# Performance work log

Hardware: AMD Instinct MI355X
Metric: run time of the kernel (lower is better)

## Reference

```python
import math
import jax, jax.numpy as jnp
from jax import lax

D_MODEL = 1024
BATCH = 32
SEQ = 256
DEPTH = 4
DEC_BATCH = 4
DEC_SEQ = 1024

GRID_W = 64
N_MIXERS = 3
N_SSM_LAYERS = (DEPTH + 2) // 3
N_GMLP_LAYERS = (DEPTH + 1) // 3
N_CONV_LAYERS = DEPTH // 3

SSM_WIDTH = D_MODEL
SSM_GROUP = 16
SSM_GROUPS = SSM_WIDTH // SSM_GROUP
SSM_STATE = 64
N_DIR = 2
DT_MIN = 1e-3
DT_MAX = 1e-1

GMLP_WIDTH = 2 * D_MODEL
GMLP_CHUNK = 128
GMLP_GROUP_DIM = 128
GMLP_GROUPS = GMLP_WIDTH // GMLP_GROUP_DIM

CONV_WIDTH = 3
FFN_HIDDEN = 4 * D_MODEL
N_MOD = 6
EPS = 1e-6


def rms_norm(x, g):
    xf = x.astype(jnp.float32)
    y = xf * lax.rsqrt(jnp.mean(xf * xf, axis=-1, keepdims=True) + EPS)
    return (y * g.astype(jnp.float32)).astype(x.dtype)


def layer_norm_plain(x):
    xf = x.astype(jnp.float32)
    mu = jnp.mean(xf, axis=-1, keepdims=True)
    xc = xf - mu
    return (xc * lax.rsqrt(jnp.mean(xc * xc, axis=-1, keepdims=True) + EPS)).astype(x.dtype)


def adaln(cond, w, b):
    m = jax.nn.silu(cond) @ w + b
    return jnp.split(m[:, None, :], N_MOD, axis=-1)


def modulate(h, shift, scale):
    return h * (1.0 + scale) + shift


def grid_pos_embed(n_tokens):
    rows = n_tokens // GRID_W
    t = jnp.arange(rows * GRID_W)
    r = (t // GRID_W).astype(jnp.float32)
    col = (t % GRID_W).astype(jnp.float32)
    quarter = D_MODEL // 4
    freq = 1.0 / (10000.0 ** (jnp.arange(quarter, dtype=jnp.float32) / quarter))
    ar = r[:, None] * freq
    ac = col[:, None] * freq
    return jnp.concatenate([jnp.sin(ar), jnp.cos(ar), jnp.sin(ac), jnp.cos(ac)], axis=-1)


def cmul(ar, ai, br, bi):
    return ar * br - ai * bi, ar * bi + ai * br


def _scan_combine(e1, e2):
    a1r, a1i, b1r, b1i = e1
    a2r, a2i, b2r, b2i = e2
    ar, ai = cmul(a2r, a2i, a1r, a1i)
    br, bi = cmul(a2r, a2i, b1r, b1i)
    return ar, ai, br + b2r, bi + b2i


def zoh(lam_re, lam_im, log_dt, b_re, b_im):
    dt = jnp.exp(log_dt.astype(jnp.float32))[..., None]
    lr = lam_re.astype(jnp.float32)
    li = lam_im.astype(jnp.float32)
    mag = jnp.exp(lr * dt)
    ab_re = mag * jnp.cos(li * dt)
    ab_im = mag * jnp.sin(li * dt)
    den = lr * lr + li * li
    nr, ni = cmul(ab_re - 1.0, ab_im, lr, -li)
    f_re, f_im = nr / den, ni / den
    bb_re, bb_im = cmul(f_re[..., None], f_im[..., None], b_re.astype(jnp.float32), b_im.astype(jnp.float32))
    return ab_re, ab_im, bb_re, bb_im


def ssm_mixer(h, w_in, lam_re, lam_im, log_dt, b_re, b_im, c_re, c_im, d_skip, w_out, h0_re, h0_im):
    bsz, length, _ = h.shape
    u = (h @ w_in).astype(jnp.float32)
    ug = u.reshape(bsz, length, SSM_GROUPS, SSM_GROUP)
    ab_re, ab_im, bb_re, bb_im = zoh(lam_re, lam_im, log_dt, b_re, b_im)
    bu_re = jnp.einsum('blgp,kgnp->kblgn', ug, bb_re)
    bu_im = jnp.einsum('blgp,kgnp->kblgn', ug, bb_im)
    y = d_skip.astype(jnp.float32) * u
    states = []
    for k, rev in ((0, False), (1, True)):
        a_re = jnp.broadcast_to(ab_re[k][None, None], bu_re[k].shape)
        a_im = jnp.broadcast_to(ab_im[k][None, None], bu_im[k].shape)
        acr, aci, sr, si = lax.associative_scan(_scan_combine, (a_re, a_im, bu_re[k], bu_im[k]), reverse=rev, axis=1)
        if h0_re is not None:
            pr, pim = cmul(acr, aci, h0_re[:, k][:, None].astype(jnp.float32), h0_im[:, k][:, None].astype(jnp.float32))
            sr, si = sr + pr, si + pim
        yk = (jnp.einsum('blgn,gpn->blgp', sr, c_re[k].astype(jnp.float32))
              - jnp.einsum('blgn,gpn->blgp', si, c_im[k].astype(jnp.float32)))
        y = y + yk.reshape(bsz, length, SSM_WIDTH)
        states.append((sr, si))
    z = jax.nn.gelu(y.astype(h.dtype))
    a, g = jnp.split(z @ w_out, 2, axis=-1)
    return a * jax.nn.sigmoid(g), states[0], states[1]


def gmlp_mixer(h, w_in, w_s, b_s, w_out):
    bsz, length, _ = h.shape
    z = jax.nn.gelu(h @ w_in)
    u, v = jnp.split(z, 2, axis=-1)
    v = layer_norm_plain(v)
    vc = v.reshape(bsz, length // GMLP_CHUNK, GMLP_CHUNK, GMLP_GROUPS, GMLP_GROUP_DIM)
    s = jnp.einsum('gpq,bcqgd->bcpgd', w_s, vc) + b_s.T[None, None, :, :, None]
    return (u * s.reshape(bsz, length, GMLP_WIDTH)) @ w_out


def conv_mixer(h, w_in, conv_w, w_out):
    gb, gc, xh = jnp.split(h @ w_in, 3, axis=-1)
    y = lax.conv_general_dilated(gc * xh, conv_w[:, None, :], window_strides=(1,),
                                 padding=((CONV_WIDTH // 2, CONV_WIDTH // 2),),
                                 dimension_numbers=('NWC', 'WIO', 'NWC'),
                                 feature_group_count=D_MODEL)
    return (gb * y) @ w_out


def sqrelu_ffn(h, w1, w2):
    return jnp.square(jax.nn.relu(h @ w1)) @ w2


def setup_inputs(seed: int = 0) -> dict:
    key = jax.random.key(seed)
    ks = jax.random.split(key, 32)
    f32 = jnp.float32

    def nrm(k, shape, scale):
        return jax.random.normal(k, shape, f32) * scale

    n_idx = jnp.arange(SSM_STATE, dtype=f32)
    ssm_shape = (N_SSM_LAYERS, N_DIR, SSM_GROUPS, SSM_STATE)
    return {
        "x_prompt": nrm(ks[0], (BATCH, SEQ, D_MODEL), 1.0),
        "x_sample": nrm(ks[1], (DEC_BATCH, DEC_SEQ, D_MODEL), 1.0),
        "state_ssm_re": nrm(ks[2], (DEC_BATCH, N_SSM_LAYERS, N_DIR, SSM_GROUPS, SSM_STATE), 0.05),
        "state_ssm_im": nrm(ks[3], (DEC_BATCH, N_SSM_LAYERS, N_DIR, SSM_GROUPS, SSM_STATE), 0.05),
        "c": nrm(ks[4], (DEC_BATCH, D_MODEL), 1.0),
        "c_ctx": nrm(ks[5], (D_MODEL,), 1.0),
        "w_mod": nrm(ks[6], (DEPTH, D_MODEL, N_MOD * D_MODEL), 0.5 * D_MODEL ** -0.5),
        "b_mod": nrm(ks[7], (DEPTH, N_MOD * D_MODEL), 0.01),
        "g_mix": 1.0 + nrm(ks[8], (DEPTH, D_MODEL), 0.02),
        "g_ffn": 1.0 + nrm(ks[9], (DEPTH, D_MODEL), 0.02),
        "ffn_w1": nrm(ks[10], (DEPTH, D_MODEL, FFN_HIDDEN), D_MODEL ** -0.5),
        "ffn_w2": nrm(ks[11], (DEPTH, FFN_HIDDEN, D_MODEL), FFN_HIDDEN ** -0.5),
        "ssm_w_in": nrm(ks[12], (N_SSM_LAYERS, D_MODEL, SSM_WIDTH), D_MODEL ** -0.5),
        "ssm_lam_re": -0.5 + nrm(ks[13], ssm_shape, 0.01),
        "ssm_lam_im": math.pi * n_idx + nrm(ks[14], ssm_shape, 0.01),
        "ssm_log_dt": jax.random.uniform(ks[15], (N_SSM_LAYERS, N_DIR, SSM_GROUPS), f32,
                                         minval=math.log(DT_MIN), maxval=math.log(DT_MAX)),
        "ssm_b_re": nrm(ks[16], ssm_shape + (SSM_GROUP,), (2.0 * SSM_GROUP) ** -0.5),
        "ssm_b_im": nrm(ks[17], ssm_shape + (SSM_GROUP,), (2.0 * SSM_GROUP) ** -0.5),
        "ssm_c_re": nrm(ks[18], (N_SSM_LAYERS, N_DIR, SSM_GROUPS, SSM_GROUP, SSM_STATE), (2.0 * SSM_STATE) ** -0.5),
        "ssm_c_im": nrm(ks[19], (N_SSM_LAYERS, N_DIR, SSM_GROUPS, SSM_GROUP, SSM_STATE), (2.0 * SSM_STATE) ** -0.5),
        "ssm_d": nrm(ks[20], (N_SSM_LAYERS, SSM_WIDTH), 1.0),
        "ssm_w_out": nrm(ks[21], (N_SSM_LAYERS, SSM_WIDTH, 2 * D_MODEL), SSM_WIDTH ** -0.5),
        "gmlp_w_in": nrm(ks[22], (N_GMLP_LAYERS, D_MODEL, 2 * GMLP_WIDTH), D_MODEL ** -0.5),
        "gmlp_w_s": nrm(ks[23], (N_GMLP_LAYERS, GMLP_GROUPS, GMLP_CHUNK, GMLP_CHUNK), GMLP_CHUNK ** -0.5),
        "gmlp_b_s": 1.0 + nrm(ks[24], (N_GMLP_LAYERS, GMLP_GROUPS, GMLP_CHUNK), 0.02),
        "gmlp_w_out": nrm(ks[25], (N_GMLP_LAYERS, GMLP_WIDTH, D_MODEL), GMLP_WIDTH ** -0.5),
        "conv_w_in": nrm(ks[26], (N_CONV_LAYERS, D_MODEL, 3 * D_MODEL), D_MODEL ** -0.5),
        "conv_w": nrm(ks[27], (N_CONV_LAYERS, CONV_WIDTH, D_MODEL), CONV_WIDTH ** -0.5),
        "conv_w_out": nrm(ks[28], (N_CONV_LAYERS, D_MODEL, D_MODEL), D_MODEL ** -0.5),
        "g_final": 1.0 + nrm(ks[29], (D_MODEL,), 0.02),
    }


def reference(x_prompt, x_sample, state_ssm_re, state_ssm_im, c, c_ctx, w_mod, b_mod, g_mix, g_ffn,
              ffn_w1, ffn_w2, ssm_w_in, ssm_lam_re, ssm_lam_im, ssm_log_dt, ssm_b_re, ssm_b_im,
              ssm_c_re, ssm_c_im, ssm_d, ssm_w_out, gmlp_w_in, gmlp_w_s, gmlp_b_s, gmlp_w_out,
              conv_w_in, conv_w, conv_w_out, g_final):
    xp = x_prompt
    n_lat = x_sample.shape[1]
    xs = x_sample + grid_pos_embed(n_lat).astype(x_sample.dtype)[None]
    cond_p = c_ctx[None, :]
    new_re, new_im = [], []
    for i in range(DEPTH):
        kind, j = i % N_MIXERS, i // N_MIXERS
        mp = adaln(cond_p, w_mod[i], b_mod[i])
        ms = adaln(c, w_mod[i], b_mod[i])
        hp = modulate(rms_norm(xp, g_mix[i]), mp[0], mp[1])
        hs = modulate(rms_norm(xs, g_mix[i]), ms[0], ms[1])
        if kind == 0:
            sp = (ssm_w_in[j], ssm_lam_re[j], ssm_lam_im[j], ssm_log_dt[j], ssm_b_re[j], ssm_b_im[j],
                  ssm_c_re[j], ssm_c_im[j], ssm_d[j], ssm_w_out[j])
            op, (fr, fi), (br, bi) = ssm_mixer(hp, *sp, None, None)
            os_, _, _ = ssm_mixer(hs, *sp, state_ssm_re[:, j], state_ssm_im[:, j])
            new_re.append(jnp.stack([fr[:, -1], br[:, 0]], axis=1))
            new_im.append(jnp.stack([fi[:, -1], bi[:, 0]], axis=1))
        elif kind == 1:
            op = gmlp_mixer(hp, gmlp_w_in[j], gmlp_w_s[j], gmlp_b_s[j], gmlp_w_out[j])
            os_ = gmlp_mixer(hs, gmlp_w_in[j], gmlp_w_s[j], gmlp_b_s[j], gmlp_w_out[j])
        else:
            op = conv_mixer(hp, conv_w_in[j], conv_w[j], conv_w_out[j])
            os_ = conv_mixer(hs, conv_w_in[j], conv_w[j], conv_w_out[j])
        xp = xp + mp[2] * op.astype(xp.dtype)
        xs = xs + ms[2] * os_.astype(xs.dtype)
        xp = xp + mp[5] * sqrelu_ffn(modulate(rms_norm(xp, g_ffn[i]), mp[3], mp[4]), ffn_w1[i], ffn_w2[i])
        xs = xs + ms[5] * sqrelu_ffn(modulate(rms_norm(xs, g_ffn[i]), ms[3], ms[4]), ffn_w1[i], ffn_w2[i])
    y_prompt = rms_norm(xp, g_final)
    y_sample = rms_norm(xs, g_final)
    return (y_prompt, y_sample, jnp.stack(new_re, axis=1), jnp.stack(new_im, axis=1))
```

## Files before the change

### kernel.hip

```cpp
#include <hip/hip_runtime.h>
#include <cstdio>
#include <cstdint>
#include <hip/hip_cooperative_groups.h>
namespace mk {
namespace cg = cooperative_groups;
#define LAS __attribute__((address_space(3)))
#define GAS __attribute__((address_space(1)))
typedef unsigned short bf16_t;
typedef short bf16x8 __attribute__((ext_vector_type(8)));
typedef short s16x4 __attribute__((ext_vector_type(4)));
typedef float f32x4 __attribute__((ext_vector_type(4)));
typedef float f32x2 __attribute__((ext_vector_type(2)));
typedef unsigned u32x4 __attribute__((ext_vector_type(4)));
typedef unsigned u32x2 __attribute__((ext_vector_type(2)));

constexpr int D = 1024, M = 12288, MP = 8192, FF = 4096, NCH = 768;
constexpr float EPS = 1e-6f;
constexpr int BM = 256, BK = 64, HALF = 128, HTB = HALF * BK * 2, STAGE_BYTES = 8 * HTB, NXCD = 8, WGM = 8;

typedef __bf16 bf16x2_t __attribute__((ext_vector_type(2)));
__device__ __forceinline__ unsigned cvt_pk_bf16(float lo, float hi) { const f32x2 v = {lo, hi}; const bf16x2_t b = __builtin_convertvector(v, bf16x2_t); return __builtin_bit_cast(unsigned, b); }
__device__ __forceinline__ float bf_lo(unsigned w) { return __uint_as_float(w << 16); }
__device__ __forceinline__ float bf_hi(unsigned w) { return __uint_as_float(w & 0xffff0000u); }
__device__ __forceinline__ float rcp_f(float x) { return __builtin_amdgcn_rcpf(x); }
__device__ __forceinline__ float rsq_f(float x) { return __builtin_amdgcn_rsqf(x); }
__device__ __forceinline__ float gelu_tanh(float x) {
    const float t = x * x * (0.044715f * -2.0f * 0.7978845608028654f * 1.4426950408889634f) + (-2.0f * 0.7978845608028654f * 1.4426950408889634f);
    return x * rcp_f(1.0f + __builtin_amdgcn_exp2f(x * t));
}
__device__ __forceinline__ float sigmoid_f(float x) { return rcp_f(1.0f + __builtin_amdgcn_exp2f(x * -1.4426950408889634f)); }
__device__ __forceinline__ int cond_of_pm(int pm) { return pm < 32 ? 0 : 1 + ((pm - 32) >> 2); }
__device__ __forceinline__ int cond_of_row(int row) { return row < MP ? 0 : 1 + ((row - MP) >> 10); }

__host__ __device__ __forceinline__ int lds_byte(int r, int c) { const int st = (r >> 4) * 2 + (c >> 5), rr = r & 15, cc = c & 31, ob = rr * 64 + cc * 2; return st * 1024 + (ob ^ (((ob >> 9) & 1) << 5)); }
__host__ __device__ __forceinline__ void stage_rc(int b, int& R, int& C) { const int st = b / 1024, sb = b % 1024, swz = sb ^ (((sb >> 9) & 1) << 5); R = (st >> 1) * 16 + swz / 64; C = (st & 1) * 32 + (swz % 64) / 2; }
__host__ __device__ __forceinline__ int perm32(int rho) { const int n = rho >> 4, i = rho & 15; return 8 * (i >> 2) + 4 * n + (i & 3); }

struct Unit { int pm, pn; };
struct Gemm { const GAS char* A; const GAS char* Bt; int K; int lda; int ldb; size_t kstepA, hstepA, tstepA; };
struct ARowMajor { static __device__ __forceinline__ unsigned voff(int R, int C, int lda) { return (unsigned)(R * lda + C) * 2u; } };
struct AGroupChunk { static __device__ __forceinline__ unsigned voff(int R, int C, int) { return (unsigned)((((C >> 4) * NCH + (R >> 4)) * 256) + (R & 15) * 16 + (C & 15)) * 2u; } };
__device__ inline Gemm gemm_rowmajor(const GAS void* A, int lda, const GAS void* Bt, int ldb, int K) {
    Gemm g; g.A = (const GAS char*)A; g.Bt = (const GAS char*)Bt; g.K = K; g.lda = lda; g.ldb = ldb; g.kstepA = BK * 2; g.hstepA = (size_t)HALF * lda * 2; g.tstepA = 2 * g.hstepA; return g; }
__device__ inline Gemm gemm_groupchunk(const GAS void* A, const GAS void* Bt, int ldb, int K) {
    Gemm g; g.A = (const GAS char*)A; g.Bt = (const GAS char*)Bt; g.K = K; g.lda = 0; g.ldb = ldb; g.kstepA = (size_t)4 * NCH * 256 * 2; g.hstepA = 8 * 256 * 2; g.tstepA = 16 * 256 * 2; return g; }

struct StaticOrder {
    int nM, nN, nwg, G, c;
    __host__ __device__ void init(int M_, int N_, int G_, int c_) { nM = M_ / BM; nN = N_ / BM; nwg = nM * nN; G = G_; c = c_; }
    __host__ __device__ bool next(int i, Unit& u) const {
        const long L = (long)i * G + c; if (L >= nwg) return false;
        int wgid = (int)L; { const int q = nwg / NXCD, r = nwg % NXCD, xcd = wgid % NXCD, off = wgid / NXCD; wgid = (xcd < r ? xcd * (q + 1) : r * (q + 1) + (xcd - r) * q) + off; }
        const int nig = WGM * nN, gid = wgid / nig, fm = gid * WGM, gsz = (nM - fm) < WGM ? (nM - fm) : WGM;
        u.pm = fm + ((wgid % nig) % gsz); u.pn = (wgid % nig) / gsz; return true;
// ... 35 lines not shown
#pragma unroll
    for (int a = 0; a < 2; ++a)
#pragma unroll
        for (int b = 0; b < 2; ++b)
#pragma unroll
            for (int m = 0; m < 4; ++m)
#pragma unroll
                for (int n = 0; n < 2; ++n) acc[a][b][m][n] = (f32x4){0.f, 0.f, 0.f, 0.f};
    bf16x8 At[4][2], B0[2][2], B1[2][2];
    const GAS char* cA = g.A + (size_t)cur.pm * tstepA; const GAS char* cB = g.Bt + (size_t)cur.pn * tstepB;
    PG8_STAGE(PG8_SB(0, 0), cB, voffB); PG8_STAGE(PG8_SB(0, 1), cB + hstepB, voffB); PG8_STAGE(PG8_SA(0, 0), cA, voffA); PG8_STAGE(PG8_SA(0, 1), cA + hstepA, voffA);
    if (wr == 1) PG8_BAR;
    PG8_WAIT_V(2); PG8_BAR;
    PG8_STAGE(PG8_SB(1, 0), cB + kstepB, voffB); PG8_STAGE(PG8_SA(1, 0), cA + kstepA, voffA); PG8_STAGE(PG8_SB(1, 1), cB + hstepB + kstepB, voffB);
    PG8_WAIT_V(6); PG8_BAR;
    for (;;) {
        const bool has_next = S.next(ui + 1, nxt);
        const GAS char* nA = has_next ? g.A + (size_t)nxt.pm * tstepA : cA; const GAS char* nB = has_next ? g.Bt + (size_t)nxt.pn * tstepB : cB;
        for (int t = 0; t < nt; t += 2) {
            const bool last = (t == nt - 2);
            const GAS char* a1 = cA + (size_t)(t + 1) * kstepA;
            const GAS char* a2 = last ? nA : cA + (size_t)(t + 2) * kstepA; const GAS char* b2 = last ? nB : cB + (size_t)(t + 2) * kstepB;
            const GAS char* a3 = a2 + kstepA; const GAS char* b3 = b2 + kstepB;
            PG8_LDB(B0, 0, 0); PG8_LDB(B1, 0, 1); PG8_SCHED; PG8_LDA(At, 0, 0); PG8_STAGE(PG8_SA(1, 1), a1 + hstepA, voffA);
            PG8_WAIT_V(8); PG8_WAIT_L(0); PG8_BAR; PG8_MMA(0, 0, At, B0); PG8_MMA(0, 1, At, B1); PG8_BAR; PG8_SCHED;
            PG8_LDA(At, 0, 1); PG8_STAGE(PG8_SB(0, 0), b2, voffB); PG8_STAGE(PG8_SB(0, 1), b2 + hstepB, voffB); PG8_STAGE(PG8_SA(0, 0), a2, voffA);
            PG8_WAIT_V(8); PG8_WAIT_L(0); PG8_BAR; PG8_MMA(1, 0, At, B0); PG8_MMA(1, 1, At, B1); PG8_BAR; PG8_SCHED;
            PG8_LDB(B0, 1, 0); PG8_LDB(B1, 1, 1); PG8_SCHED; PG8_LDA(At, 1, 0); PG8_STAGE(PG8_SA(0, 1), a2 + hstepA, voffA);
            PG8_WAIT_V(8); PG8_WAIT_L(0); PG8_BAR; PG8_MMA(0, 0, At, B0); PG8_MMA(0, 1, At, B1); PG8_BAR; PG8_SCHED;
            PG8_LDA(At, 1, 1); PG8_STAGE(PG8_SB(1, 0), b3, voffB); PG8_STAGE(PG8_SB(1, 1), b3 + hstepB, voffB); PG8_STAGE(PG8_SA(1, 0), a3, voffA);
            PG8_WAIT_V(8); PG8_WAIT_L(0); PG8_BAR; PG8_MMA(1, 0, At, B0); PG8_MMA(1, 1, At, B1); PG8_BAR; PG8_SCHED;
        }
        if (wr == 0) PG8_BAR;
        E(acc, cur, wr, wc, fr, fq);
        if (!has_next) break;
#pragma unroll
        for (int a = 0; a < 2; ++a)
#pragma unroll
            for (int b = 0; b < 2; ++b)
#pragma unroll
                for (int m = 0; m < 4; ++m)
#pragma unroll
                    for (int n = 0; n < 2; ++n) acc[a][b][m][n] = (f32x4){0.f, 0.f, 0.f, 0.f};
        cur = nxt; cA = nA; cB = nB; ++ui;
        if (wr == 1) PG8_BAR;
    }
    PG8_WAIT_V(0);
    PG8_BAR;
#undef PG8_SA
#undef PG8_SB
#undef PG8_STAGE
#undef PG8_LDA
#undef PG8_LDB
#undef PG8_MMA
#undef PG8_WAIT_V
#undef PG8_WAIT_L
#undef PG8_BAR
#undef PG8_SCHED
}

typedef const f32x4 (&AccRef)[2][2][4][2];

__device__ __forceinline__ void load_rstd(const GAS float* rowss, int ns, int row0, int fq, float (&rs)[2][4]) {
    f32x4 a[2][4];
#pragma unroll
    for (int ai = 0; ai < 2; ++ai)
#pragma unroll
        for (int m = 0; m < 4; ++m) { const GAS f32x4* p = (const GAS f32x4*)(rowss + (size_t)(row0 + ai * HALF + m * 16) * 32) + fq; a[ai][m] = p[0] + p[4]; }
#pragma unroll
    for (int ai = 0; ai < 2; ++ai)
#pragma unroll
        for (int m = 0; m < 4; ++m) { float t = (a[ai][m][0] + a[ai][m][1]) + (a[ai][m][2] + a[ai][m][3]); t += __shfl_xor(t, 16); t += __shfl_xor(t, 32);
            rs[ai][m] = rsq_f(t * (1.0f / D) + EPS); }
}

template <int ACT> struct EpiIn {
    static constexpr bool PERM = true;
    GAS bf16_t* O; int ldc; const GAS float* rowss; int ns; const GAS float* sw; int swld; GAS float* vstat;
    __device__ __forceinline__ void operator()(AccRef acc, const Unit& u, int wr, int wc, int fr, int fq) const {
        const int row0 = u.pm * BM + wr * 64 + fr, col0 = u.pn * BM + wc * 32 + 8 * fq;
        float rs[2][4]; load_rstd(rowss, ns, row0, fq, rs);
        const GAS float* swp = sw + (unsigned)(cond_of_pm(u.pm) * swld + col0);
        const bool stats = ACT == 2 && u.pn >= 8;
#pragma unroll
        for (int bj = 0; bj < 2; ++bj) {
            const f32x4 b0 = *(const GAS f32x4*)(swp + bj * HALF), b1 = *(const GAS f32x4*)(swp + bj * HALF + 4);
#pragma unroll
            for (int ai = 0; ai < 2; ++ai)
#pragma unroll
                for (int m = 0; m < 4; ++m) {
                    const unsigned r = (unsigned)(row0 + ai * HALF + m * 16);
                    f32x4 v0 = acc[ai][bj][m][0] * rs[ai][m] + b0, v1 = acc[ai][bj][m][1] * rs[ai][m] + b1;
                    if (ACT == 1) {
#pragma unroll
                        for (int j = 0; j < 4; ++j) { const float a = fmaxf(v0[j], 0.f), b = fmaxf(v1[j], 0.f); v0[j] = a * a; v1[j] = b * b; } }
                    if (ACT == 2) {
#pragma unroll
                        for (int j = 0; j < 4; ++j) { v0[j] = gelu_tanh(v0[j]); v1[j] = gelu_tanh(v1[j]); } }
                    u32x4 w; w.x = cvt_pk_bf16(v0[0], v0[1]); w.y = cvt_pk_bf16(v0[2], v0[3]); w.z = cvt_pk_bf16(v1[0], v1[1]); w.w = cvt_pk_bf16(v1[2], v1[3]);
                    *(GAS u32x4*)(O + (r * (unsigned)ldc + (unsigned)(col0 + bj * HALF))) = w;
                    if (ACT == 2) { if (stats) {
                        float a = (v0[0] + v0[1]) + (v0[2] + v0[3]) + (v1[0] + v1[1]) + (v1[2] + v1[3]);
                        float b = (v0[0] * v0[0] + v0[1] * v0[1]) + (v0[2] * v0[2] + v0[3] * v0[3]) + (v1[0] * v1[0] + v1[1] * v1[1]) + (v1[2] * v1[2] + v1[3] * v1[3]);
                        a += __shfl_xor(a, 16); a += __shfl_xor(a, 32); b += __shfl_xor(b, 16); b += __shfl_xor(b, 32);
                        if (fq == 0) *(GAS f32x2*)(vstat + (r * 64u + (unsigned)(((u.pn - 8) * 2 + bj) * 4 + wc)) * 2u) = (f32x2){a, b}; } }
                }
        }
    }
};
struct EpiU {
    static constexpr bool PERM = true;
    GAS bf16_t* UgS; const GAS float* rowss; const GAS float* sw;
    __device__ __forceinline__ void operator()(AccRef acc, const Unit& u, int wr, int wc, int fr, int fq) const {
        const int row0 = u.pm * BM + wr * 64 + fr, col0 = u.pn * BM + wc * 32 + 8 * fq;
        float rs[2][4]; load_rstd(rowss, 16, row0, fq, rs);
        const GAS float* swp = sw + (size_t)cond_of_pm(u.pm) * 1024 + col0;
#pragma unroll
        for (int bj = 0; bj < 2; ++bj) {
            const f32x4 b0 = *(const GAS f32x4*)(swp + bj * HALF), b1 = *(const GAS f32x4*)(swp + bj * HALF + 4);
            const int g = (col0 + bj * HALF) >> 4, p0 = (col0 & 15);
#pragma unroll
            for (int ai = 0; ai < 2; ++ai)
#pragma unroll
                for (int m = 0; m < 4; ++m) {
                    const f32x4 v0 = acc[ai][bj][m][0] * rs[ai][m] + b0, v1 = acc[ai][bj][m][1] * rs[ai][m] + b1;
                    u32x4 w; w.x = cvt_pk_bf16(v0[0], v0[1]); w.y = cvt_pk_bf16(v0[2], v0[3]); w.z = cvt_pk_bf16(v1[0], v1[1]); w.w = cvt_pk_bf16(v1[2], v1[3]);
                    const int chunk = u.pm * 16 + ai * 8 + wr * 4 + m;
                    *(GAS u32x4*)(UgS + ((size_t)g * NCH + chunk) * 512 + fr * 16 + p0) = w;
                }
        }
    }
};
struct EpiF32 {
    static constexpr bool PERM = true;
    GAS float* C; int ldc;
    __device__ __forceinline__ void operator()(AccRef acc, const Unit& u, int wr, int wc, int fr, int fq) const {
        const int row0 = u.pm * BM + wr * 64 + fr, col0 = wc * 32 + 8 * fq;
#pragma unroll
        for (int ai = 0; ai < 2; ++ai)
#pragma unroll
            for (int m = 0; m < 4; ++m) { GAS float* rp = C + (size_t)(row0 + ai * HALF + m * 16) * ldc + col0;
#pragma unroll
                for (int bj = 0; bj < 2; ++bj) { *(GAS f32x4*)(rp + bj * HALF) = acc[ai][bj][m][0]; *(GAS f32x4*)(rp + bj * HALF + 4) = acc[ai][bj][m][1]; } }
    }
};
struct EpiY {
    static constexpr bool PERM = true;
    GAS bf16_t* Zg;
    __device__ __forceinline__ void operator()(AccRef acc, const Unit& u, int wr, int wc, int fr, int fq) const {
        const int row0 = u.pm * BM + wr * 64 + fr, col0 = wc * 32 + 8 * fq;
#pragma unroll
        for (int ai = 0; ai < 2; ++ai)
#pragma unroll
            for (int m = 0; m < 4; ++m) { GAS bf16_t* rp = Zg + (size_t)(row0 + ai * HALF + m * 16) * 256 + col0;
#pragma unroll
                for (int bj = 0; bj < 2; ++bj) { const f32x4 v0 = acc[ai][bj][m][0], v1 = acc[ai][bj][m][1];
                    u32x4 w; w.x = cvt_pk_bf16(gelu_tanh(v0[0]), gelu_tanh(v0[1])); w.y = cvt_pk_bf16(gelu_tanh(v0[2]), gelu_tanh(v0[3]));
                    w.z = cvt_pk_bf16(gelu_tanh(v1[0]), gelu_tanh(v1[1])); w.w = cvt_pk_bf16(gelu_tanh(v1[2]), gelu_tanh(v1[3]));
                    *(GAS u32x4*)(rp + bj * HALF) = w; } }
    }
};
template <bool GATED> struct EpiRes {
    static constexpr bool PERM = true;
    GAS float* X; GAS bf16_t* XN; const GAS float* gate; const GAS float* gsn; GAS float* rowss_next;
    __device__ __forceinline__ void operator()(AccRef acc, const Unit& u, int wr, int wc, int fr, int fq) const {
        constexpr int NB = GATED ? 1 : 2;
        const int row0 = u.pm * BM + wr * 64 + fr, col0 = u.pn * (GATED ? HALF : BM) + wc * 32 + 8 * fq;
        const int ci = cond_of_pm(u.pm);
#pragma unroll
        for (int bj = 0; bj < NB; ++bj) {
            const int col = col0 + bj * HALF;
            const f32x4 g0 = *(const GAS f32x4*)(gate + (size_t)ci * 6144 + col), g1 = *(const GAS f32x4*)(gate + (size_t)ci * 6144 + col + 4);
            f32x4 n0 = {0.f, 0.f, 0.f, 0.f}, n1 = n0;
            if (gsn) { n0 = *(const GAS f32x4*)(gsn + ci * 1024 + col); n1 = *(const GAS f32x4*)(gsn + ci * 1024 + col + 4); }
#pragma unroll
            for (int ai = 0; ai < 2; ++ai) {
                f32x4 xv[4][2];
#pragma unroll
                for (int m = 0; m < 4; ++m) { const GAS float* xp = X + (size_t)(row0 + ai * HALF + m * 16) * D + col; xv[m][0] = *(const GAS f32x4*)xp; xv[m][1] = *(const GAS f32x4*)(xp + 4); }
#pragma unroll
                for (int m = 0; m < 4; ++m) {
                    GAS float* xp = X + (size_t)(row0 + ai * HALF + m * 16) * D + col;
                    f32x4 v0 = acc[ai][bj][m][0], v1 = acc[ai][bj][m][1];
                    if (GATED) { const f32x4 q0 = acc[ai][1][m][0], q1 = acc[ai][1][m][1];
#pragma unroll
                        for (int j = 0; j < 4; ++j) { v0[j] *= sigmoid_f(q0[j]); v1[j] *= sigmoid_f(q1[j]); } }
                    const f32x4 x0 = xv[m][0] + g0 * v0, x1 = xv[m][1] + g1 * v1;
                    *(GAS f32x4*)xp = x0; *(GAS f32x4*)(xp + 4) = x1;
                    if (gsn) {
                        float a = (x0[0] * x0[0] + x0[1] * x0[1]) + (x0[2] * x0[2] + x0[3] * x0[3]) + (x1[0] * x1[0] + x1[1] * x1[1]) + (x1[2] * x1[2] + x1[3] * x1[3]);
                        const f32x4 y0 = x0 * n0, y1 = x1 * n1;
                        u32x4 w; w.x = cvt_pk_bf16(y0[0], y0[1]); w.y = cvt_pk_bf16(y0[2], y0[3]); w.z = cvt_pk_bf16(y1[0], y1[1]); w.w = cvt_pk_bf16(y1[2], y1[3]);
                        *(GAS u32x4*)(XN + (size_t)(row0 + ai * HALF + m * 16) * D + col) = w;
                        a += __shfl_xor(a, 16); a += __shfl_xor(a, 32);
                        if (fq == 0) rowss_next[(size_t)(row0 + ai * HALF + m * 16) * 32 + (GATED ? u.pn * 4 + wc : (u.pn * 2 + bj) * 4 + wc)] = a;
                    }
// ... 57 lines not shown
            __builtin_amdgcn_fence(__ATOMIC_ACQUIRE, "agent");
            xb_add(&bar[XB_XGEN(bx_)], 1u);
            asm volatile("s_waitcnt vmcnt(0)" ::: "memory");
        } else {
            XB_SPIN(xb_ld(&bar[XB_XGEN(bx_)]) == gen, bar);
            __builtin_amdgcn_fence(__ATOMIC_ACQUIRE, "agent");
            asm volatile("s_waitcnt vmcnt(0)" ::: "memory");
        }
    }
    __syncthreads();
}

constexpr size_t MiB = 1u << 20;
constexpr size_t WS_CTL = 0, CTL_BYTES = 2 * MiB;
constexpr int CW_BAR = 4096;
constexpr size_t WS_TAB = 2 * MiB;
constexpr size_t TAB_GSA = WS_TAB, TAB_GSB = TAB_GSA + 4 * 5 * 1024 * 4, TAB_SWA = TAB_GSB + 4 * 5 * 1024 * 4, TAB_SWB = TAB_SWA + 4 * 5 * 4096 * 4, TAB_LAMT = TAB_SWB + 4 * 5 * 4096 * 4;
static_assert(TAB_LAMT + 2 * 64 * 2 * 64 * 2 * 4 <= 4 * MiB, "tables");
constexpr size_t WS_W1 = 4 * MiB, WS_W2 = 36 * MiB, WS_SWIN = 68 * MiB, WS_SWOUT = 72 * MiB, WS_GWIN = 80 * MiB, WS_GWOUT = 88 * MiB, WS_GWS = 92 * MiB,
                 WS_CWIN = 93 * MiB, WS_CWOUT = 99 * MiB, WS_BTY = 101 * MiB, WS_BTS = 133 * MiB;
constexpr size_t WS_XN = 149 * MiB;
constexpr size_t WS_R = 173 * MiB;
constexpr size_t WS_R2 = 269 * MiB;
constexpr size_t WS_ROWSS = 317 * MiB;
constexpr size_t WS_VSTAT = 329 * MiB;
constexpr size_t WS_MODS = 335 * MiB;
constexpr size_t WS_END = 336 * MiB;

constexpr int LDS_BYTES = 147456;
constexpr int MISC_OFF = STAGE_BYTES;

struct Args { const float* in[30]; float* out; unsigned char* ws; int ph_lo, ph_hi; };

__device__ __forceinline__ unsigned f2bf(float f) { unsigned u = __builtin_bit_cast(unsigned, f); return (u + 0x7fffu + ((u >> 16) & 1u)) >> 16; }
__device__ __forceinline__ unsigned pk2(float lo, float hi) { return f2bf(lo) | (f2bf(hi) << 16); }
__device__ __forceinline__ float wave_sum(float v) {
#pragma unroll
    for (int o = 1; o < 64; o <<= 1) v += __shfl_xor(v, o);
    return v;
}
template <int MAP> __device__ __forceinline__ int rowmap(int n) {
    if (MAP == 1) { const int half = n >> 10, c = n & 1023; return (c >> 7) * 256 + half * 128 + (c & 127); }
    return n;
}
template <int MAP> __device__ __forceinline__ void transpose_item(const GAS float* W, int K, int N, GAS bf16_t* WT, LAS float* scr, int item, int lane) {
    const int nblk = N / 32, kb = item / nblk, nb = item % nblk, k0 = 64 * kb, n0 = 32 * nb;
    float wv[32];
#pragma unroll
    for (int i = 0; i < 32; ++i) wv[i] = W[(size_t)(k0 + 2 * i + (lane >> 5)) * N + n0 + (lane & 31)];
#pragma unroll
    for (int i = 0; i < 32; ++i) scr[(2 * i + (lane >> 5)) * 33 + (lane & 31)] = wv[i];
    asm volatile("s_waitcnt lgkmcnt(0)" ::: "memory");
    const int c = lane & 7;
#pragma unroll
    for (int j = 0; j < 4; ++j) { const int n = (lane >> 3) + 8 * j; const LAS float* s = scr + (8 * c) * 33 + n;
        u32x4 o; o.x = pk2(s[0 * 33], s[1 * 33]); o.y = pk2(s[2 * 33], s[3 * 33]); o.z = pk2(s[4 * 33], s[5 * 33]); o.w = pk2(s[6 * 33], s[7 * 33]);
        *(GAS u32x4*)(WT + (size_t)rowmap<MAP>(n0 + n) * K + k0 + 8 * c) = o; }
    asm volatile("s_waitcnt lgkmcnt(0)" ::: "memory");
}

__device__ __forceinline__ void ssm_build(const Args& a, int j, int g, LAS unsigned char* lds, GAS unsigned char* ws) {
    const int tid = threadIdx.x;
    LAS float* PR = (LAS float*)lds;
    LAS float* PI = PR + 2 * 17 * 64;
    LAS float* BR = PI + 2 * 17 * 64;
    LAS float* BI = BR + 2 * 64 * 16;
    LAS float* CR = BI + 2 * 64 * 16;
// ... 146 lines not shown
                t = wave_sum(t);
                if (lane == 0) dst[ci * dld + r + nn] = t; }
        }
    }
}
__device__ __forceinline__ void sw_mix_job(GAS unsigned char* ws, const GAS float* mods, int l, int wv, int nw, int lane) {
    GAS float* swA = (GAS float*)(ws + TAB_SWA);
    if (l == 0) sw_job(mods, 0, 0, (const GAS bf16_t*)(ws + WS_SWIN), 1024, swA, 1024, wv, nw, lane);
    else if (l == 1) sw_job(mods, 1, 0, (const GAS bf16_t*)(ws + WS_GWIN), 4096, swA + 1 * 5 * 4096, 4096, wv, nw, lane);
    else if (l == 2) sw_job(mods, 2, 0, (const GAS bf16_t*)(ws + WS_CWIN), 3072, swA + 2 * 5 * 4096, 3072, wv, nw, lane);
    else sw_job(mods, 3, 0, (const GAS bf16_t*)(ws + WS_SWIN) + (size_t)D * D, 1024, swA + 3 * 5 * 4096, 1024, wv, nw, lane);
}
__device__ __forceinline__ void sw_ffn_job(GAS unsigned char* ws, const GAS float* mods, int l, int wv, int nw, int lane) {
    sw_job(mods, l, 3, (const GAS bf16_t*)(ws + WS_W1) + (size_t)l * D * FF, 4096, (GAS float*)(ws + TAB_SWB) + l * 5 * 4096, 4096, wv, nw, lane);
}

constexpr int NPH = 28;
#ifndef MK_ALLCG
#define MK_ALLCG 0
#endif
__global__ void __launch_bounds__(512, 2) fwd(Args args) {
    extern __shared__ __attribute__((aligned(16))) unsigned char lds_raw[];
    LAS unsigned char* lds = (LAS unsigned char*)lds_raw;
    volatile LAS unsigned* MISC = (volatile LAS unsigned*)(lds + MISC_OFF);
    const int tid = threadIdx.x, lane = tid & 63, wave = __builtin_amdgcn_readfirstlane(tid >> 6);
    const int G = gridDim.x, bx = blockIdx.x, vcu = (G % 8 == 0) ? (bx % 8) * (G / 8) + bx / 8 : bx;
    GAS unsigned* ctl = (GAS unsigned*)((GAS unsigned char*)args.ws + WS_CTL);
    for (int u = tid; u < 64; u += 512) MISC[u] = 0u;
    __syncthreads();
    XcdBarrier bar = xcd_barrier_post(ctl + CW_BAR, MISC + 8);
#ifdef MK_RANGE
    const int lo = args.ph_lo, hi = args.ph_hi;
#else
    constexpr int lo = 0, hi = 27;
#endif
    int ph = 0;
#define IN_PH (lo <= ph && ph < hi)
#define SEAM() do { if (IN_PH && ph + 1 < hi) { if (ph == 0 || MK_ALLCG) cg::this_grid().sync(); else xcd_barrier(bar); } ++ph; } while (0)

    const int gw = vcu * 8 + wave, NGW = G * 8;
#define PH_PTRS() GAS unsigned char* ws = (GAS unsigned char*)args.ws; asm volatile("" : "+s"(ws)); \
    int tid_o_ = threadIdx.x; asm volatile("" : "+v"(tid_o_)); const int tid = tid_o_, lane = tid_o_ & 63; (void)tid; (void)lane; \
    GAS float* X = (GAS float*)args.out; GAS bf16_t* XN = (GAS bf16_t*)(ws + WS_XN); GAS float* mods = (GAS float*)(ws + WS_MODS); \
    GAS float* gsA = (GAS float*)(ws + TAB_GSA); GAS float* gsB = (GAS float*)(ws + TAB_GSB); GAS float* swA = (GAS float*)(ws + TAB_SWA); GAS float* swB = (GAS float*)(ws + TAB_SWB); \
    GAS float* rowss = (GAS float*)(ws + WS_ROWSS); GAS float* vstat = (GAS float*)(ws + WS_VSTAT); \
    GAS bf16_t* Hb = (GAS bf16_t*)(ws + WS_R); GAS bf16_t* UgS = (GAS bf16_t*)(ws + WS_R); GAS float* Sloc = (GAS float*)(ws + WS_R + 48 * MiB); GAS bf16_t* Zg = (GAS bf16_t*)(ws + WS_R + 48 * MiB); GAS bf16_t* A2 = (GAS bf16_t*)(ws + WS_R2); \
    (void)X; (void)XN; (void)mods; (void)gsA; (void)gsB; (void)swA; (void)swB; (void)rowss; (void)vstat; (void)Hb; (void)UgS; (void)Sloc; (void)Zg; (void)A2;
#define PH_LAYER() const GAS float* rs_mix = rowss + (size_t)(2 * layer) * M * 32; GAS float* rs_ffn = rowss + (size_t)(2 * layer + 1) * M * 32; GAS float* rs_next = rowss + (size_t)((2 * layer + 2) & 7) * M * 32; \
    const GAS float* modl = mods + (size_t)layer * 5 * 6144; (void)rs_mix; (void)rs_ffn; (void)rs_next; (void)modl;

    if (IN_PH) { PH_PTRS();
        const bool ssm_blk = bx < 128 && G == 256;
        if (G == 256) { if (bx < 128) ssm_build(args, bx >> 6, bx & 63, lds, ws); else for (int t = bx - 128; t < 192; t += 128) mods_task(args, mods, lds, t, tid); }
        else { for (int t = bx; t < 128; t += G) ssm_build(args, t >> 6, t & 63, lds, ws); for (int t = bx; t < 192; t += G) mods_task(args, mods, lds, t, tid); }
        __syncthreads();
        LAS float* scr = (LAS float*)(lds + wave * 16384);
        constexpr int I_W1 = 2048, I_W2 = 2048, I_SI = 512, I_SO = 1024, I_GI = 2048, I_GO = 1024, I_CI = 1536, I_CO = 512;
        constexpr int NT = 4 * I_W1 + 4 * I_W2 + 2 * I_SI + 2 * I_SO + I_GI + I_GO + I_CI + I_CO;
        const int nvw = G == 256 ? 3072 : NGW;
        const int vid0 = G == 256 ? (ssm_blk ? bx * 8 + wave : 1024 + ((bx - 128) * 8 + wave) * 2) : bx * 8 + wave;
        for (int rep = 0; rep < ((G == 256 && !ssm_blk) ? 2 : 1); ++rep)
        for (int it = vid0 + rep; it < NT; it += nvw) {
            int r = it;
            if (r < 4 * I_W1) { const int l = r / I_W1; transpose_item<0>(((const GAS float*)args.in[10]) + (size_t)l * D * FF, D, FF, (GAS bf16_t*)(ws + WS_W1) + (size_t)l * D * FF, scr, r % I_W1, lane); continue; } r -= 4 * I_W1;
            if (r < 4 * I_W2) { const int l = r / I_W2; transpose_item<0>(((const GAS float*)args.in[11]) + (size_t)l * D * FF, FF, D, (GAS bf16_t*)(ws + WS_W2) + (size_t)l * D * FF, scr, r % I_W2, lane); continue; } r -= 4 * I_W2;
            if (r < 2 * I_SI) { const int l = r / I_SI; transpose_item<0>(((const GAS float*)args.in[12]) + (size_t)l * D * D, D, D, (GAS bf16_t*)(ws + WS_SWIN) + (size_t)l * D * D, scr, r % I_SI, lane); continue; } r -= 2 * I_SI;
            if (r < 2 * I_SO) { const int l = r / I_SO; transpose_item<1>(((const GAS float*)args.in[21]) + (size_t)l * D * 2048, D, 2048, (GAS bf16_t*)(ws + WS_SWOUT) + (size_t)l * D * 2048, scr, r % I_SO, lane); continue; } r -= 2 * I_SO;
// ... 16 lines not shown
            gsA[i] = ((const GAS float*)args.in[8])[l * 1024 + c] * (1.0f + md[1024 + c]); gsB[i] = ((const GAS float*)args.in[9])[l * 1024 + c] * (1.0f + md[4 * 1024 + c]); }
        sw_mix_job(ws, mods, 0, gw, NGW, lane);
        for (int row = gw; row < M; row += 3 * NGW) {
            const GAS float* gm = ((const GAS float*)args.in[8]);
            f32x4 v[3][4];
#pragma unroll
            for (int rr = 0; rr < 3; ++rr)
#pragma unroll
                for (int q = 0; q < 4; ++q) v[rr][q] = ((const GAS f32x4*)(X + (size_t)(row + rr * NGW) * D) + lane)[64 * q];
#pragma unroll
            for (int rr = 0; rr < 3; ++rr) {
                const int r = row + rr * NGW, ci = cond_of_row(r); const GAS float* md = mods + ((size_t)0 * 5 + ci) * 6144;
                float t = 0.f;
#pragma unroll
                for (int q = 0; q < 4; ++q) t += (v[rr][q][0] * v[rr][q][0] + v[rr][q][1] * v[rr][q][1]) + (v[rr][q][2] * v[rr][q][2] + v[rr][q][3] * v[rr][q][3]);
                t = wave_sum(t);
                if (lane < 32) rowss[(size_t)r * 32 + lane] = lane == 0 ? t : 0.f;
                GAS u32x2* o = (GAS u32x2*)(XN + (size_t)r * D) + lane;
#pragma unroll
                for (int q = 0; q < 4; ++q) { const int c = 256 * q + 4 * lane; const f32x4 gg = *(const GAS f32x4*)(gm + c), sc = *(const GAS f32x4*)(md + 1024 + c);
                    const f32x4 y = v[rr][q] * gg * (sc + 1.0f); u32x2 w; w.x = cvt_pk_bf16(y[0], y[1]); w.y = cvt_pk_bf16(y[2], y[3]); o[64 * q] = w; }
            }
        }
    }
    SEAM();
#pragma unroll 1
    for (int layer = 0; layer < 4; ++layer) {
        const int kind = layer % 3, j = layer / 3;
        if (kind == 0) {
            if (IN_PH) { PH_PTRS(); PH_LAYER(); const Gemm g = gemm_rowmajor(XN, D, (const GAS bf16_t*)(ws + WS_SWIN) + (size_t)j * D * D, D, D); StaticOrder S; S.init(M, D, G, bx);
                EpiU E{UgS, rs_mix, swA + layer * 5 * 4096}; gemm_phase<EpiU, ARowMajor, StaticOrder>(lds, g, S, E);
                if (layer == 0 && bx >= 192) sw_ffn_job(ws, mods, 0, (bx - 192) * 8 + wave, (G - 192) * 8, lane); }
            SEAM();
            if (IN_PH) { PH_PTRS(); PH_LAYER(); const Gemm g = gemm_rowmajor(UgS, 512, (const GAS bf16_t*)(ws + WS_BTS) + (size_t)j * 64 * 256 * 256, 256, 256); SsmOrder S{G, bx};
                EpiF32 E{Sloc, 256}; gemm_phase<EpiF32, ARowMajor, SsmOrder>(lds, g, S, E); }
            SEAM();
            if (IN_PH) { PH_PTRS(); PH_LAYER();
                const GAS float* lamT = (const GAS float*)(ws + TAB_LAMT);
                GAS float* new_re = (GAS float*)args.out + (size_t)M * D; GAS float* new_im = new_re + 32 * 2 * 2 * 64 * 64;
                for (int task = gw; task < 64 * 36 * 2; task += NGW) {
                    const int k = task & 1, seq = (task >> 1) % 36, g = task / 72;
                    const int c0 = seq < 32 ? seq * 16 : 512 + (seq - 32) * 64, nc = seq < 32 ? 16 : 64;
                    const float lr = lamT[(((size_t)j * 64 + g) * 2 + k) * 128 + 2 * lane], li = lamT[(((size_t)j * 64 + g) * 2 + k) * 128 + 2 * lane + 1];
                    float sr = 0.f, si = 0.f;
                    if (seq >= 32) { const size_t o = ((((size_t)(seq - 32) * 2 + j) * 2 + k) * 64 + g) * 64 + lane; sr = ((const GAS float*)args.in[2])[o]; si = ((const GAS float*)args.in[3])[o]; }
                    const GAS float* sl = Sloc + ((size_t)g * NCH) * 256 + k * 128 + lane;
                    GAS bf16_t* so = UgS + ((size_t)g * NCH) * 512 + 256 + k * 128 + lane;
                    for (int i = 0; i < nc; ++i) {
                        const int c = k == 0 ? c0 + i : c0 + nc - 1 - i;
                        so[(size_t)c * 512] = (bf16_t)f2bf(sr); so[(size_t)c * 512 + 64] = (bf16_t)f2bf(si);
                        const float ar = sl[(size_t)c * 256], ai = sl[(size_t)c * 256 + 64];
                        const float nr = lr * sr - li * si + ar, ni = lr * si + li * sr + ai; sr = nr; si = ni;
                    }
                    if (seq < 32) { const size_t o = ((((size_t)seq * 2 + j) * 2 + k) * 64 + g) * 64 + lane; new_re[o] = sr; new_im[o] = si; }
                }
            }
            SEAM();
            if (IN_PH) { PH_PTRS(); PH_LAYER(); const Gemm g = gemm_rowmajor(UgS, 512, (const GAS bf16_t*)(ws + WS_BTY) + (size_t)j * 64 * 256 * 512, 512, 512); SsmOrder S{G, bx};
                EpiY E{Zg}; gemm_phase<EpiY, ARowMajor, SsmOrder>(lds, g, S, E); }
            SEAM();
            if (IN_PH) { PH_PTRS(); PH_LAYER(); const Gemm g = gemm_groupchunk(Zg, (const GAS bf16_t*)(ws + WS_SWOUT) + (size_t)j * D * 2048, D, D); StaticOrder S; S.init(M, 2048, G, bx);
                EpiRes<true> E{X, XN, modl + 2 * 1024, gsB + layer * 5 * 1024, rs_ffn}; gemm_phase<EpiRes<true>, AGroupChunk, StaticOrder>(lds, g, S, E); }
            SEAM();
        } else if (kind == 1) {
            if (IN_PH) { PH_PTRS(); PH_LAYER(); const Gemm g = gemm_rowmajor(XN, D, (const GAS bf16_t*)(ws + WS_GWIN), D, D); StaticOrder S; S.init(M, 4096, G, bx);
                EpiIn<2> E{Hb, 4096, rs_mix, 16, swA + layer * 5 * 4096, 4096, vstat}; gemm_phase<EpiIn<2>, ARowMajor, StaticOrder>(lds, g, S, E); }
            SEAM();
            if (IN_PH) { PH_PTRS(); PH_LAYER();
                const GAS bf16_t* Wsb = (const GAS bf16_t*)(ws + WS_GWS); const GAS float* b_s = ((const GAS float*)args.in[24]);
                constexpr int VST = 288;
                for (int unit = vcu; unit < 96 * 16; unit += G) {
                    const int c = unit >> 4, g = unit & 15, row0 = c * 128;
                    __syncthreads();
                    LAS f32x2* mr = (LAS f32x2*)(lds + 128 * VST);
                    if (tid < 128) { const GAS f32x4* p = (const GAS f32x4*)(vstat + (size_t)(row0 + tid) * 128); float s1 = 0.f, s2 = 0.f;
#pragma unroll
                        for (int q = 0; q < 32; ++q) { const f32x4 v = p[q]; s1 += v[0] + v[2]; s2 += v[1] + v[3]; }
                        const float mu = s1 * (1.0f / 2048.0f), var = s2 * (1.0f / 2048.0f) - mu * mu; mr[tid] = (f32x2){mu, rsq_f(fmaxf(var, 0.f) + EPS)}; }
                    __syncthreads();
#pragma unroll
                    for (int i = 0; i < 4; ++i) { const int pc = tid + 512 * i, q = pc >> 4, d8 = pc & 15;
                        const u32x4 w = *(const GAS u32x4*)(Hb + (size_t)(row0 + q) * 4096 + 2048 + g * 128 + d8 * 8);
                        const f32x2 st = mr[q]; const float mu = st[0], rstd = st[1];
                        u32x4 o; o.x = cvt_pk_bf16((bf_lo(w.x) - mu) * rstd, (bf_hi(w.x) - mu) * rstd); o.y = cvt_pk_bf16((bf_lo(w.y) - mu) * rstd, (bf_hi(w.y) - mu) * rstd);
                        o.z = cvt_pk_bf16((bf_lo(w.z) - mu) * rstd, (bf_hi(w.z) - mu) * rstd); o.w = cvt_pk_bf16((bf_lo(w.w) - mu) * rstd, (bf_hi(w.w) - mu) * rstd);
                        *(LAS u32x4*)(lds + q * VST + d8 * 16) = o; }
                    __syncthreads();
                    f32x4 acc[8];
#pragma unroll
                    for (int nt = 0; nt < 8; ++nt) acc[nt] = (f32x4){0.f, 0.f, 0.f, 0.f};
                    const int fr = lane & 15, fq = lane >> 4;
#pragma unroll
// ... 77 lines not shown
                t = wave_sum(t); const float r0 = rsq_f(t * (1.0f / D) + EPS);
                GAS f32x4* xr = (GAS f32x4*)(X + (size_t)(row + rr * NGW) * D) + lane;
#pragma unroll
                for (int q = 0; q < 4; ++q) xr[64 * q] = v[rr][q] * r0 * gq[q]; }
        }
    }
    ++ph;
#undef IN_PH
#undef SEAM
}

static bool launch(void* const* d_in, float* out, unsigned char* ws, int lo, int hi, hipStream_t stream) {
    static int grid = 0;
    if (grid == 0) {
        int dev = 0, cus = 0, per_cu = 0;
        if (hipGetDevice(&dev) != hipSuccess || hipDeviceGetAttribute(&cus, hipDeviceAttributeMultiprocessorCount, dev) != hipSuccess) { grid = -1; return false; }
        if (hipFuncSetAttribute((const void*)fwd, hipFuncAttributeMaxDynamicSharedMemorySize, LDS_BYTES) != hipSuccess) { fprintf(stderr, "hipFuncSetAttribute failed\n"); grid = -1; return false; }
        if (hipOccupancyMaxActiveBlocksPerMultiprocessor(&per_cu, (const void*)fwd, 512, LDS_BYTES) != hipSuccess || per_cu < 1) { fprintf(stderr, "occupancy query: %d\n", per_cu); (void)hipGetLastError(); per_cu = 1; }
        grid = cus;
    }
    if (grid < 0) return false;
    Args a{};
    for (int i = 0; i < 30; ++i) a.in[i] = (const float*)d_in[i];
    a.out = out; a.ws = ws; a.ph_lo = lo; a.ph_hi = hi;
    void* kargs[] = {&a};
    const hipError_t e = hipLaunchCooperativeKernel((const void*)fwd, dim3(grid), dim3(512), kargs, LDS_BYTES, stream);
    if (e != hipSuccess) { fprintf(stderr, "cooperative launch failed: %s (grid %d)\n", hipGetErrorString(e), grid); return false; }
    return true;
}
}
extern "C" void kernel_launch(void* const* d_in, const int* in_sizes, int n_in, void* d_out, int out_size, void* d_ws, size_t ws_size, hipStream_t stream) {
    if (n_in != 30 || ws_size < mk::WS_END) { fprintf(stderr, "kernel_launch: unexpected n_in %d / ws %zu\n", n_in, ws_size); return; }
    (void)hipMemsetAsync((char*)d_ws + mk::WS_CTL, 0, mk::CTL_BYTES, stream);
    mk::launch(d_in, (float*)d_out, (unsigned char*)d_ws, 0, 27, stream);
}
```

Baseline: 1.863 ms.

## Fuse S5 chunk scan into state GEMM epilogue and merge SSM phases

Replaces the fp32 intermediate write of the S5 chunk-state GEMM and the separate scan phase with a fused epilogue. After the pipeline drains, accumulators are staged into swizzled LDS and the per-chunk recurrence runs there, writing carried states to UgS and the final states to the output. The scan-state GEMM and the Y GEMM now share one phase with only a local fence instead of grid barriers, which cuts the phase count from 27 to 23. In exchange the scan is serialized inside each GEMM tile's workgroup, and correctness depends on the SsmOrder tile assignment keeping each scan's dependencies local to that workgroup.

```diff
diff --git a/kernel.hip b/kernel.hip
--- a/kernel.hip
+++ b/kernel.hip
@@ -20,6 +20,7 @@
 
 typedef __bf16 bf16x2_t __attribute__((ext_vector_type(2)));
 __device__ __forceinline__ unsigned cvt_pk_bf16(float lo, float hi) { const f32x2 v = {lo, hi}; const bf16x2_t b = __builtin_convertvector(v, bf16x2_t); return __builtin_bit_cast(unsigned, b); }
+__device__ __forceinline__ unsigned f2bf(float f) { unsigned u = __builtin_bit_cast(unsigned, f); return (u + 0x7fffu + ((u >> 16) & 1u)) >> 16; }
 __device__ __forceinline__ float bf_lo(unsigned w) { return __uint_as_float(w << 16); }
 __device__ __forceinline__ float bf_hi(unsigned w) { return __uint_as_float(w & 0xffff0000u); }
 __device__ __forceinline__ float rcp_f(float x) { return __builtin_amdgcn_rcpf(x); }
@@ -121,7 +122,7 @@
             PG8_WAIT_V(8); PG8_WAIT_L(0); PG8_BAR; PG8_MMA(1, 0, At, B0); PG8_MMA(1, 1, At, B1); PG8_BAR; PG8_SCHED;
         }
         if (wr == 0) PG8_BAR;
-        E(acc, cur, wr, wc, fr, fq);
+        if constexpr (!Epi::AFTER_DRAIN) E(acc, cur, wr, wc, fr, fq);
         if (!has_next) break;
 #pragma unroll
         for (int a = 0; a < 2; ++a)
@@ -136,6 +137,7 @@
     }
     PG8_WAIT_V(0);
     PG8_BAR;
+    if constexpr (Epi::AFTER_DRAIN) E.fused(acc, cur, wr, wc, fr, fq, lds, tid);
 #undef PG8_SA
 #undef PG8_SB
 #undef PG8_STAGE
@@ -164,7 +166,7 @@
 }
 
 template <int ACT> struct EpiIn {
-    static constexpr bool PERM = true;
+    static constexpr bool PERM = true, AFTER_DRAIN = false;
     GAS bf16_t* O; int ldc; const GAS float* rowss; int ns; const GAS float* sw; int swld; GAS float* vstat;
     __device__ __forceinline__ void operator()(AccRef acc, const Unit& u, int wr, int wc, int fr, int fq) const {
         const int row0 = u.pm * BM + wr * 64 + fr, col0 = u.pn * BM + wc * 32 + 8 * fq;
@@ -198,7 +200,7 @@
     }
 };
 struct EpiU {
-    static constexpr bool PERM = true;
+    static constexpr bool PERM = true, AFTER_DRAIN = false;
     GAS bf16_t* UgS; const GAS float* rowss; const GAS float* sw;
     __device__ __forceinline__ void operator()(AccRef acc, const Unit& u, int wr, int wc, int fr, int fq) const {
         const int row0 = u.pm * BM + wr * 64 + fr, col0 = u.pn * BM + wc * 32 + 8 * fq;
@@ -220,21 +222,43 @@
         }
     }
 };
-struct EpiF32 {
-    static constexpr bool PERM = true;
-    GAS float* C; int ldc;
-    __device__ __forceinline__ void operator()(AccRef acc, const Unit& u, int wr, int wc, int fr, int fq) const {
-        const int row0 = u.pm * BM + wr * 64 + fr, col0 = wc * 32 + 8 * fq;
-#pragma unroll
-        for (int ai = 0; ai < 2; ++ai)
-#pragma unroll
-            for (int m = 0; m < 4; ++m) { GAS float* rp = C + (size_t)(row0 + ai * HALF + m * 16) * ldc + col0;
-#pragma unroll
-                for (int bj = 0; bj < 2; ++bj) { *(GAS f32x4*)(rp + bj * HALF) = acc[ai][bj][m][0]; *(GAS f32x4*)(rp + bj * HALF + 4) = acc[ai][bj][m][1]; } }
+struct EpiScan {
+    static constexpr bool PERM = true, AFTER_DRAIN = true;
+    GAS bf16_t* UgS; const GAS float* lamT; const GAS float* h0_re; const GAS float* h0_im; GAS float* new_re; GAS float* new_im; int j;
+    static __device__ __forceinline__ int lidx(int row, int col) { return row * 128 + ((((col >> 2) ^ row) & 31) << 2) + (col & 3); }
+    __device__ __forceinline__ void fused(AccRef acc, const Unit& u, int wr, int wc, int fr, int fq, LAS unsigned char* lds, int tid) const {
+        LAS float* T = (LAS float*)lds;
+        const int g = u.pn, mt = u.pm - 3 * g, n = tid & 63, slot = __builtin_amdgcn_readfirstlane(tid >> 6);
+        const int len = mt < 2 ? 16 : 64, nsq = mt < 2 ? 2 : (slot < 4 ? 1 : 0), sl0 = mt < 2 ? slot * 2 : slot;
+#pragma unroll 1
+        for (int k = 0; k < 2; ++k) {
+#pragma unroll
+            for (int ai = 0; ai < 2; ++ai)
+#pragma unroll
+                for (int m = 0; m < 4; ++m) { const int row = ai * HALF + wr * 64 + m * 16 + fr;
+#pragma unroll
+                    for (int nn = 0; nn < 2; ++nn) { const int col = wc * 32 + 8 * fq + 4 * nn; *(LAS f32x4*)(T + lidx(row, col)) = k == 0 ? acc[ai][0][m][nn] : acc[ai][1][m][nn]; } }
+            __syncthreads();
+            const float lr = lamT[(((unsigned)j * 64 + g) * 2 + k) * 128 + 2 * n], li = lamT[(((unsigned)j * 64 + g) * 2 + k) * 128 + 2 * n + 1];
+            for (int q = 0; q < nsq; ++q) {
+                const int sl = sl0 + q, r0 = sl * len;
+                float sr = 0.f, si = 0.f;
+                if (mt == 2) { const unsigned o = ((((unsigned)sl * 2 + j) * 2 + k) * 64 + g) * 64 + n; sr = h0_re[o]; si = h0_im[o]; }
+                GAS bf16_t* so = UgS + ((size_t)g * NCH + mt * 256) * 512 + 256 + k * 128 + n;
+                for (int i = 0; i < len; ++i) {
+                    const int row = k == 0 ? r0 + i : r0 + len - 1 - i;
+                    so[(unsigned)row * 512u] = (bf16_t)f2bf(sr); so[(unsigned)row * 512u + 64u] = (bf16_t)f2bf(si);
+                    const float ar = T[lidx(row, n)], ai2 = T[lidx(row, 64 + n)];
+                    const float nr = lr * sr - li * si + ar, ni = lr * si + li * sr + ai2; sr = nr; si = ni;
+                }
+                if (mt < 2) { const unsigned o = ((((unsigned)(mt * 16 + sl) * 2 + j) * 2 + k) * 64 + g) * 64 + n; new_re[o] = sr; new_im[o] = si; }
+            }
+            __syncthreads();
+        }
     }
 };
 struct EpiY {
-    static constexpr bool PERM = true;
+    static constexpr bool PERM = true, AFTER_DRAIN = false;
     GAS bf16_t* Zg;
     __device__ __forceinline__ void operator()(AccRef acc, const Unit& u, int wr, int wc, int fr, int fq) const {
         const int row0 = u.pm * BM + wr * 64 + fr, col0 = wc * 32 + 8 * fq;
@@ -250,7 +274,7 @@
     }
 };
 template <bool GATED> struct EpiRes {
-    static constexpr bool PERM = true;
+    static constexpr bool PERM = true, AFTER_DRAIN = false;
     GAS float* X; GAS bf16_t* XN; const GAS float* gate; const GAS float* gsn; GAS float* rowss_next;
     __device__ __forceinline__ void operator()(AccRef acc, const Unit& u, int wr, int wc, int fr, int fq) const {
         constexpr int NB = GATED ? 1 : 2;
@@ -374,7 +398,6 @@
 
 struct Args { const float* in[30]; float* out; unsigned char* ws; int ph_lo, ph_hi; };
 
-__device__ __forceinline__ unsigned f2bf(float f) { unsigned u = __builtin_bit_cast(unsigned, f); return (u + 0x7fffu + ((u >> 16) & 1u)) >> 16; }
 __device__ __forceinline__ unsigned pk2(float lo, float hi) { return f2bf(lo) | (f2bf(hi) << 16); }
 __device__ __forceinline__ float wave_sum(float v) {
 #pragma unroll
@@ -587,7 +610,7 @@
 #ifdef MK_RANGE
     const int lo = args.ph_lo, hi = args.ph_hi;
 #else
-    constexpr int lo = 0, hi = 27;
+    constexpr int lo = 0, hi = 23;
 #endif
     int ph = 0;
 #define IN_PH (lo <= ph && ph < hi)
@@ -670,32 +693,13 @@
                 EpiU E{UgS, rs_mix, swA + layer * 5 * 4096}; gemm_phase<EpiU, ARowMajor, StaticOrder>(lds, g, S, E);
                 if (layer == 0 && bx >= 192) sw_ffn_job(ws, mods, 0, (bx - 192) * 8 + wave, (G - 192) * 8, lane); }
             SEAM();
-            if (IN_PH) { PH_PTRS(); PH_LAYER(); const Gemm g = gemm_rowmajor(UgS, 512, (const GAS bf16_t*)(ws + WS_BTS) + (size_t)j * 64 * 256 * 256, 256, 256); SsmOrder S{G, bx};
-                EpiF32 E{Sloc, 256}; gemm_phase<EpiF32, ARowMajor, SsmOrder>(lds, g, S, E); }
-            SEAM();
-            if (IN_PH) { PH_PTRS(); PH_LAYER();
-                const GAS float* lamT = (const GAS float*)(ws + TAB_LAMT);
-                GAS float* new_re = (GAS float*)args.out + (size_t)M * D; GAS float* new_im = new_re + 32 * 2 * 2 * 64 * 64;
-                for (int task = gw; task < 64 * 36 * 2; task += NGW) {
-                    const int k = task & 1, seq = (task >> 1) % 36, g = task / 72;
-                    const int c0 = seq < 32 ? seq * 16 : 512 + (seq - 32) * 64, nc = seq < 32 ? 16 : 64;
-                    const float lr = lamT[(((size_t)j * 64 + g) * 2 + k) * 128 + 2 * lane], li = lamT[(((size_t)j * 64 + g) * 2 + k) * 128 + 2 * lane + 1];
-                    float sr = 0.f, si = 0.f;
-                    if (seq >= 32) { const size_t o = ((((size_t)(seq - 32) * 2 + j) * 2 + k) * 64 + g) * 64 + lane; sr = ((const GAS float*)args.in[2])[o]; si = ((const GAS float*)args.in[3])[o]; }
-                    const GAS float* sl = Sloc + ((size_t)g * NCH) * 256 + k * 128 + lane;
-                    GAS bf16_t* so = UgS + ((size_t)g * NCH) * 512 + 256 + k * 128 + lane;
-                    for (int i = 0; i < nc; ++i) {
-                        const int c = k == 0 ? c0 + i : c0 + nc - 1 - i;
-                        so[(size_t)c * 512] = (bf16_t)f2bf(sr); so[(size_t)c * 512 + 64] = (bf16_t)f2bf(si);
-                        const float ar = sl[(size_t)c * 256], ai = sl[(size_t)c * 256 + 64];
-                        const float nr = lr * sr - li * si + ar, ni = lr * si + li * sr + ai; sr = nr; si = ni;
-                    }
-                    if (seq < 32) { const size_t o = ((((size_t)seq * 2 + j) * 2 + k) * 64 + g) * 64 + lane; new_re[o] = sr; new_im[o] = si; }
-                }
-            }
-            SEAM();
-            if (IN_PH) { PH_PTRS(); PH_LAYER(); const Gemm g = gemm_rowmajor(UgS, 512, (const GAS bf16_t*)(ws + WS_BTY) + (size_t)j * 64 * 256 * 512, 512, 512); SsmOrder S{G, bx};
-                EpiY E{Zg}; gemm_phase<EpiY, ARowMajor, SsmOrder>(lds, g, S, E); }
+            if (IN_PH) { PH_PTRS(); PH_LAYER(); SsmOrder S{G, bx};
+                { const Gemm g = gemm_rowmajor(UgS, 512, (const GAS bf16_t*)(ws + WS_BTS) + (size_t)j * 64 * 256 * 256, 256, 256);
+                  EpiScan E{UgS, (const GAS float*)(ws + TAB_LAMT), ((const GAS float*)args.in[2]), ((const GAS float*)args.in[3]), (GAS float*)args.out + (size_t)M * D, (GAS float*)args.out + (size_t)M * D + 32 * 2 * 2 * 64 * 64, j};
+                  gemm_phase<EpiScan, ARowMajor, SsmOrder>(lds, g, S, E); }
+                asm volatile("s_waitcnt vmcnt(0)" ::: "memory"); __syncthreads(); __builtin_amdgcn_fence(__ATOMIC_ACQUIRE, "agent"); asm volatile("s_waitcnt vmcnt(0)" ::: "memory"); __syncthreads();
+                { const Gemm g = gemm_rowmajor(UgS, 512, (const GAS bf16_t*)(ws + WS_BTY) + (size_t)j * 64 * 256 * 512, 512, 512);
+                  EpiY E{Zg}; gemm_phase<EpiY, ARowMajor, SsmOrder>(lds, g, S, E); } }
             SEAM();
             if (IN_PH) { PH_PTRS(); PH_LAYER(); const Gemm g = gemm_groupchunk(Zg, (const GAS bf16_t*)(ws + WS_SWOUT) + (size_t)j * D * 2048, D, D); StaticOrder S; S.init(M, 2048, G, bx);
                 EpiRes<true> E{X, XN, modl + 2 * 1024, gsB + layer * 5 * 1024, rs_ffn}; gemm_phase<EpiRes<true>, AGroupChunk, StaticOrder>(lds, g, S, E); }
@@ -839,5 +843,5 @@
 extern "C" void kernel_launch(void* const* d_in, const int* in_sizes, int n_in, void* d_out, int out_size, void* d_ws, size_t ws_size, hipStream_t stream) {
     if (n_in != 30 || ws_size < mk::WS_END) { fprintf(stderr, "kernel_launch: unexpected n_in %d / ws %zu\n", n_in, ws_size); return; }
     (void)hipMemsetAsync((char*)d_ws + mk::WS_CTL, 0, mk::CTL_BYTES, stream);
-    mk::launch(d_in, (float*)d_out, (unsigned char*)d_ws, 0, 27, stream);
-}
+    mk::launch(d_in, (float*)d_out, (unsigned char*)d_ws, 0, 23, stream);
+}
```

Result: no change. 1.831 ms (-1.7%).
